# Kernel tuning notes

Measured on AMD Instinct MI355X. Metric: run time of the kernel, lower is better.

The kernel has to match this reference:

```python
import jax, jax.numpy as jnp
from jax import lax

D_MODEL = 2048
BATCH = 4
SEQ = 2048
DEPTH = 2
DEC_BATCH = 128
DEC_SEQ = 8

N_META = 16
N_AB = (DEPTH + 1) // 2
N_C = DEPTH // 2
MIX_A = D_MODEL // 2
NH_A = 4
HD_A = MIX_A // NH_A
CHUNK_A = 128
RG_W = D_MODEL // 2
RG_BLOCKS = 8
RG_BW = RG_W // RG_BLOCKS
CONV_W = 4
RG_C = 8.0
PROJ_AB = 4 * MIX_A + 2 * NH_A + 2 * RG_W
HD_C = 64
NH_C = D_MODEL // HD_C
DECAY_LORA = 96
AAA_LORA = 96
GATE_LORA = 256
D_FF = 4 * D_MODEL
LN_EPS = 1e-5
GN_EPS = 64e-5
ALPHA = (2.0 * DEPTH) ** 0.25
BETA = (8.0 * DEPTH) ** -0.25


def layer_norm(x, g, b, eps=LN_EPS):
    xf = x.astype(jnp.float32)
    mu = jnp.mean(xf, axis=-1, keepdims=True)
    var = jnp.mean(jnp.square(xf - mu), axis=-1, keepdims=True)
    return ((xf - mu) * lax.rsqrt(var + eps) * g + b).astype(x.dtype)


def sq_relu_mlp(x, w_up, w_down):
    return jnp.square(jax.nn.relu(x @ w_up)) @ w_down


def mlstm_chunk(carry, inp):
    C, n, m = carry
    q, k, v, ig, lf = inp
    L = q.shape[1]
    Fh = jnp.swapaxes(jnp.cumsum(lf, axis=1), 1, 2)
    igh = jnp.swapaxes(ig, 1, 2)
    logD = Fh[..., :, None] - Fh[..., None, :] + igh[..., None, :]
    logD = jnp.where(jnp.tril(jnp.ones((L, L), bool)), logD, -jnp.inf)
    b = Fh + m[..., None]
    m_row = jnp.maximum(b, jnp.max(logD, axis=-1))
    inter = jnp.exp(b - m_row)
    s = jnp.einsum('blhd,bmhd->bhlm', q, k) * jnp.exp(logD - m_row[..., None])
    num = jnp.einsum('bhlm,bmhd->bhld', s, v) + inter[..., None] * jnp.einsum('blhk,bhkv->bhlv', q, C)
    den = jnp.sum(s, axis=-1) + inter * jnp.einsum('blhk,bhk->bhl', q, n)
    h = num / jnp.maximum(jnp.abs(den), jnp.exp(-m_row))[..., None]
    FL = Fh[..., -1]
    wj = FL[..., None] - Fh + igh
    m_new = jnp.maximum(FL + m, jnp.max(wj, axis=-1))
    wexp = jnp.exp(wj - m_new[..., None])
    dec = jnp.exp(FL + m - m_new)
    C_new = dec[..., None, None] * C + jnp.einsum('bhl,blhk,blhv->bhkv', wexp, k, v)
    n_new = dec[..., None] * n + jnp.einsum('bhl,blhk->bhk', wexp, k)
    return (C_new, n_new, m_new), jnp.swapaxes(h, 1, 2)


def mlstm_seq(state, q, k, v, ig, lf, lead):
    B, T = q.shape[:2]
    ins = (q, k, v, ig, lf)
    if lead > 0:
        state, h_lead = mlstm_chunk(state, tuple(a[:, :lead] for a in ins))
        ins = tuple(a[:, lead:] for a in ins)
    rest = T - lead
    if rest % CHUNK_A == 0 and rest >= CHUNK_A:
        nc = rest // CHUNK_A
        split = lambda a: jnp.swapaxes(a.reshape((B, nc, CHUNK_A) + a.shape[2:]), 0, 1)
        state, h = lax.scan(mlstm_chunk, state, tuple(split(a) for a in ins))
        h = jnp.swapaxes(h, 0, 1)
        h = h.reshape((B, rest) + h.shape[3:])
    else:
        state, h = mlstm_chunk(state, ins)
    if lead > 0:
        h = jnp.concatenate([h_lead, h], axis=1)
    return state, h


def causal_conv(xb, buf, w, b):
    T = xb.shape[1]
    xp = jnp.concatenate([buf.astype(xb.dtype), xb], axis=1)
    out = b + sum(xp[:, j:j + T] * w[j] for j in range(CONV_W))
    return out, xp[:, T:]


def block_diag(x, w, b):
    xb = x.reshape(x.shape[:-1] + (RG_BLOCKS, RG_BW))
    return jnp.einsum('btni,nij->btnj', xb, w).reshape(x.shape) + b


def _lin_combine(e1, e2):
    return (e1[0] * e2[0], e2[0] * e1[1] + e2[1])


def rglru(x, h0, wa, ba, wx, bx, lam):
    r = jax.nn.sigmoid(block_diag(x, wa, ba))
    gi = jax.nn.sigmoid(block_diag(x, wx, bx))
    log_a = -RG_C * r * jax.nn.softplus(-lam.astype(jnp.float32))
    a = jnp.exp(log_a)
    u = jnp.sqrt(-jnp.expm1(2.0 * log_a)) * (gi * x)
    u = u.at[:, 0].add(a[:, 0] * h0)
    _, h = lax.associative_scan(_lin_combine, (a, u), axis=1)
    return h, h[:, -1]


def ab_mixer(x, C0, n0, m0, h0, conv0, p, i, lead):
    B, T, _ = x.shape
    z = x @ p['w_in_ab'][i]
    cuts = [MIX_A, 2 * MIX_A, 3 * MIX_A, 4 * MIX_A, 4 * MIX_A + 2 * NH_A, 4 * MIX_A + 2 * NH_A + RG_W]
    q, k, v, o, gates, xr, gr = jnp.split(z, cuts, axis=-1)
    heads = lambda t: t.astype(jnp.float32).reshape(B, T, NH_A, HD_A)
    gates = gates.astype(jnp.float32) + p['b_if_ab'][i].astype(jnp.float32)
    ig, lf = gates[..., :NH_A], jax.nn.log_sigmoid(gates[..., NH_A:])
    st0 = (C0.astype(jnp.float32), n0.astype(jnp.float32), m0.astype(jnp.float32))
    (C, n, m), hm = mlstm_seq(st0, heads(q), heads(k) * HD_A ** -0.5, heads(v), ig, lf, lead)
    mu = jnp.mean(hm, axis=-1, keepdims=True)
    var = jnp.mean(jnp.square(hm - mu), axis=-1, keepdims=True)
    hm = (hm - mu) * lax.rsqrt(var + LN_EPS) * p['mlstm_norm_g'][i].reshape(NH_A, HD_A)
    hm = hm.reshape(B, T, MIX_A) * jax.nn.sigmoid(o.astype(jnp.float32))
    xc, conv_new = causal_conv(xr, conv0, p['rg_conv_w'][i], p['rg_conv_b'][i])
    hr, h_last = rglru(xc.astype(jnp.float32), h0.astype(jnp.float32), p['rg_wa'][i], p['rg_ba'][i],
                       p['rg_wx'][i], p['rg_bx'][i], p['rg_lambda'][i])
    yr = hr * jax.nn.gelu(gr.astype(jnp.float32))
    y = jnp.concatenate([hm, yr], axis=-1).astype(x.dtype) @ p['w_out_ab'][i]
    return y.astype(x.dtype), C, n, m, h_last, conv_new


def rwkv_step(S, inp):
    r, w, k, v, a, b = inp
    sa = jnp.einsum('bhvk,bhk->bhv', S, a)
    S = S * w[:, :, None, :] + sa[..., None] * b[:, :, None, :] + v[..., None] * k[:, :, None, :]
    return S, jnp.einsum('bhvk,bhk->bhv', S, r)


def rwkv_mixer(x, S0, x_last, p, i):
    B, T, D = x.shape
    xf = x.astype(jnp.float32)
    x_prev = jnp.concatenate([x_last.astype(jnp.float32)[:, None], xf[:, :-1]], axis=1)
    xs = xf[:, :, None] + (x_prev - xf)[:, :, None] * p['rw_mu'][i]
    xr, xw, xk, xv, xa, xg = (xs[:, :, j] for j in range(6))
    r = xr @ p['rw_wr'][i]
    k = xk @ p['rw_wk'][i]
    v = xv @ p['rw_wv'][i]
    w = -jax.nn.softplus(-(p['rw_w0'][i] + jnp.tanh(xw @ p['rw_w1'][i]) @ p['rw_w2'][i])) - 0.5
    a = jax.nn.sigmoid(p['rw_a0'][i] + (xa @ p['rw_a1'][i]) @ p['rw_a2'][i])
    g = jax.nn.sigmoid(xg @ p['rw_g1'][i]) @ p['rw_g2'][i]
    heads = lambda t: t.astype(jnp.float32).reshape(B, T, NH_C, HD_C)
    kk = heads(k * p['rw_kk'][i])
    kk = kk / jnp.maximum(jnp.sqrt(jnp.sum(jnp.square(kk), axis=-1, keepdims=True)), 1e-12)
    k = k * (1.0 + (a - 1.0) * p['rw_ka'][i])
    rh, kh, vh = heads(r), heads(k), heads(v)
    seq = (rh, heads(jnp.exp(-jnp.exp(w))), kh, vh, -kk, kk * heads(a))
    S, y = lax.scan(rwkv_step, S0.astype(jnp.float32), tuple(jnp.moveaxis(t, 1, 0) for t in seq))
    y = jnp.moveaxis(y, 0, 1)
    mu = jnp.mean(y, axis=-1, keepdims=True)
    var = jnp.mean(jnp.square(y - mu), axis=-1, keepdims=True)
    yn = ((y - mu) * lax.rsqrt(var + GN_EPS)).reshape(B, T, D) * p['rw_lnx_g'][i] + p['rw_lnx_b'][i]
    bonus = jnp.sum(rh * kh * p['rw_rk'][i], axis=-1, keepdims=True) * vh
    out = ((yn + bonus.reshape(B, T, D)) * g).astype(x.dtype) @ p['rw_wo'][i]
    return out.astype(x.dtype), S, x[:, -1]


def trunk(h, states, p, lead):
    mC, mn, mm, rgh, rgc, rwS, rwx = states
    out = [[] for _ in range(7)]
    for layer in range(DEPTH):
        i = layer // 2
        if layer % 2 == 0:
            y, *new = ab_mixer(h, mC[i], mn[i], mm[i], rgh[i], rgc[i], p, i, lead)
            for lst, s in zip(out[:5], new):
                lst.append(s)
        else:
            y, *new = rwkv_mixer(h, rwS[i], rwx[i], p, i)
            for lst, s in zip(out[5:], new):
                lst.append(s)
        h = layer_norm(ALPHA * h + y, p['ln1_g'][layer], p['ln1_b'][layer])
        h = layer_norm(ALPHA * h + sq_relu_mlp(h, p['w_up'][layer], p['w_down'][layer]),
                       p['ln2_g'][layer], p['ln2_b'][layer])
    return h, [jnp.stack(lst) for lst in out]


def setup_inputs(seed: int = 0) -> dict:
    key = jax.random.key(seed)
    keys = list(jax.random.split(key, 64))
    nrm = lambda shape, scale: scale * jax.random.normal(keys.pop(), shape, jnp.float32)
    unif = lambda shape, lo, hi: jax.random.uniform(keys.pop(), shape, jnp.float32, lo, hi)
    D = D_MODEL
    s = unif((N_AB, RG_W), 0.9, 0.999) ** (1.0 / RG_C)
    return {
        'x_prompt': nrm((BATCH, SEQ, D), 1.0),
        'x_sample': nrm((DEC_BATCH, DEC_SEQ, D), 1.0),
        'state_mlstm_C': nrm((N_AB, DEC_BATCH, NH_A, HD_A, HD_A), 0.05),
        'state_mlstm_n': nrm((N_AB, DEC_BATCH, NH_A, HD_A), 0.05),
        'state_mlstm_m': nrm((N_AB, DEC_BATCH, NH_A), 1.0),
        'state_rglru_h': nrm((N_AB, DEC_BATCH, RG_W), 0.5),
        'state_rglru_conv': nrm((N_AB, DEC_BATCH, CONV_W - 1, RG_W), 1.0),
        'state_rwkv_S': nrm((N_C, DEC_BATCH, NH_C, HD_C, HD_C), 0.1),
        'state_rwkv_shift': nrm((N_C, DEC_BATCH, D), 1.0),
        'meta_tokens': nrm((N_META, D), 1.0),
        'w_in_ab': nrm((N_AB, D, PROJ_AB), D ** -0.5),
        'b_if_ab': jnp.concatenate([nrm((N_AB, NH_A), 0.1), 3.0 + unif((N_AB, NH_A), 0.0, 3.0)], axis=-1),
        'mlstm_norm_g': 1.0 + nrm((N_AB, MIX_A), 0.02),
        'rg_conv_w': nrm((N_AB, CONV_W, RG_W), CONV_W ** -0.5),
        'rg_conv_b': nrm((N_AB, RG_W), 0.02),
        'rg_wa': nrm((N_AB, RG_BLOCKS, RG_BW, RG_BW), RG_BW ** -0.5),
        'rg_ba': nrm((N_AB, RG_W), 0.02),
        'rg_wx': nrm((N_AB, RG_BLOCKS, RG_BW, RG_BW), RG_BW ** -0.5),
        'rg_bx': nrm((N_AB, RG_W), 0.02),
        'rg_lambda': jnp.log(s) - jnp.log1p(-s),
        'w_out_ab': nrm((N_AB, MIX_A + RG_W, D), (MIX_A + RG_W) ** -0.5 * BETA),
        'rw_mu': unif((N_C, 6, D), 0.0, 1.0),
        'rw_wr': nrm((N_C, D, D), D ** -0.5),
        'rw_wk': nrm((N_C, D, D), D ** -0.5),
        'rw_wv': nrm((N_C, D, D), D ** -0.5),
        'rw_wo': nrm((N_C, D, D), D ** -0.5 * BETA),
        'rw_w0': unif((N_C, D), -6.0, 0.5),
        'rw_w1': nrm((N_C, D, DECAY_LORA), D ** -0.5),
        'rw_w2': nrm((N_C, DECAY_LORA, D), 0.1 * DECAY_LORA ** -0.5),
        'rw_a0': nrm((N_C, D), 0.1),
# ... rest of the reference not shown
```

## Files before the change

### kernel.hip

```cpp
#include <hip/hip_runtime.h>
#include <cstdio>
#include <cstdint>

#define GAS __attribute__((address_space(1)))
#define LAS __attribute__((address_space(3)))
typedef unsigned short bf16_t;
typedef short bf16x8 __attribute__((ext_vector_type(8)));
typedef short s16x4 __attribute__((ext_vector_type(4)));
typedef float f32x4 __attribute__((ext_vector_type(4)));
typedef float f32x2 __attribute__((ext_vector_type(2)));
typedef unsigned u32x4 __attribute__((ext_vector_type(4)));
typedef unsigned u32x2 __attribute__((ext_vector_type(2)));

constexpr int D = 2048, NB = 4, SEQ = 2048, NMETA = 16, TP = SEQ + NMETA  , DB = 128, DS = 8;
constexpr int MPR = NB * TP  , MSA = DB * DS  , M = MPR + MSA  , MP = 9472  ;
constexpr int NHA = 4, HDA = 256, MIXA = 1024, RGW = 1024, PROJ = 6152, NZ = 6144, DFF = 8192;
constexpr int NHC = 32, HDC = 64;
constexpr float ALPHA = 1.4142135623730951f;
constexpr float LN_EPS = 1e-5f, GN_EPS = 64e-5f;
constexpr int NWAVES = 8, NTHREADS = 512;

constexpr size_t O_YP = 0, O_YS = O_YP + (size_t)NB * SEQ * D, O_PC = O_YS + (size_t)DB * DS * D, O_PN = O_PC + (size_t)NB * NHA * HDA * HDA,
                 O_PM = O_PN + (size_t)NB * NHA * HDA, O_PH = O_PM + NB * NHA, O_PCV = O_PH + (size_t)NB * RGW, O_PS = O_PCV + (size_t)NB * 3 * RGW,
                 O_PX = O_PS + (size_t)NB * NHC * HDC * HDC, O_SC = O_PX + (size_t)NB * D, O_SN = O_SC + (size_t)DB * NHA * HDA * HDA,
// ... 678 lines not shown
    const int b = __builtin_bit_cast(int, v);
    const float t0 = __builtin_bit_cast(float, __builtin_amdgcn_readlane(b, 15)), t1 = __builtin_bit_cast(float, __builtin_amdgcn_readlane(b, 31)), t2 = __builtin_bit_cast(float, __builtin_amdgcn_readlane(b, 47));
    const int q = lane >> 4;
    return v + ((q >= 1 ? t0 : 0.f) + (q >= 2 ? t1 : 0.f) + (q >= 3 ? t2 : 0.f));
}
__device__ __forceinline__ float wave_scan_max(float v, int lane) {
    v = fmaxf(v, dpp_fill<0x111>(-3e38f, v)); v = fmaxf(v, dpp_fill<0x112>(-3e38f, v)); v = fmaxf(v, dpp_fill<0x114>(-3e38f, v)); v = fmaxf(v, dpp_fill<0x118>(-3e38f, v));
    const int b = __builtin_bit_cast(int, v);
    const float t0 = __builtin_bit_cast(float, __builtin_amdgcn_readlane(b, 15)), t1 = __builtin_bit_cast(float, __builtin_amdgcn_readlane(b, 31)), t2 = __builtin_bit_cast(float, __builtin_amdgcn_readlane(b, 47));
    const int q = lane >> 4;
    return fmaxf(v, fmaxf(fmaxf(q >= 1 ? t0 : -3e38f, q >= 2 ? t1 : -3e38f), q >= 3 ? t2 : -3e38f));
}
__device__ __forceinline__ void mlstm_prompt_job(Frame& F, const Args& args, int jid) {
    using namespace ml;
    const int b = jid / (NHA * NSL), h = (jid / NSL) % NHA, sl = jid % NSL;
    const int tid = F.tid, lane = F.lane, w = F.wave, q = lane >> 4, c = lane & 15;
    LAS unsigned char* L = F.lds;
    const bf16_t* zin = (const bf16_t*)(F.ws + WS_ZIN); const float* gates = (const float*)(F.ws + WS_GATES);
    bf16_t* hm = (bf16_t*)(F.ws + WS_HM);
    const int rb = b * TP;
    for (int i = tid; i < (LO_GF - LO_VT) / 4; i += NTHREADS) ((LAS unsigned*)(L + LO_VT))[i] = 0u;
    f32x4 st[2][NVT];
#pragma unroll
    for (int a = 0; a < 2; ++a)
#pragma unroll
        for (int v = 0; v < NVT; ++v) st[a][v] = (f32x4){0.f, 0.f, 0.f, 0.f};
    float m_run = 0.f;
    float gq_i0 = -1e30f, gq_i1 = -1e30f, gq_f0 = 1e30f, gq_f1 = 1e30f, m_gate = 0.f;
#define ML_GATES_LOAD(chn_) do { const int r0n_ = ((chn_) == 0) ? 0 : 16 + 128 * ((chn_) - 1), Lcn_ = ((chn_) == 0) ? 16 : 128; const size_t gr_ = (size_t)(rb + r0n_); \
        gq_i0 = -1e30f; gq_i1 = -1e30f; gq_f0 = 1e30f; gq_f1 = 1e30f; \
        if (2 * lane < Lcn_) { gq_i0 = gates[(gr_ + 2 * lane) * 8 + h]; gq_f0 = gates[(gr_ + 2 * lane) * 8 + 4 + h]; } \
        if (2 * lane + 1 < Lcn_) { gq_i1 = gates[(gr_ + 2 * lane + 1) * 8 + h]; gq_f1 = gates[(gr_ + 2 * lane + 1) * 8 + 4 + h]; } } while (0)
#define ML_GATES_MATH(buf_) do { LAS float* gF_ = (LAS float*)(L + LO_GF + (buf_) * GATE_BLK); LAS float* gG_ = gF_ + 128; LAS float* gM_ = gF_ + 256; LAS float* sc_ = gF_ + 384; \
        const int j0 = 2 * lane, j1 = 2 * lane + 1; \
        const float lf0 = log_sigmoidf_(gq_f0), lf1 = log_sigmoidf_(gq_f1);         \
        const float ps = wave_scan_sum(lf0 + lf1, lane); \
        const float ex = ps - (lf0 + lf1); \
        const float F0 = ex + lf0, F1 = F0 + lf1; \
        const float g0 = gq_i0 - F0, g1 = gq_i1 - F1; \
        const float pm = wave_scan_max(fmaxf(g0, g1), lane); \
        const float pme = dpp_fill<0x138>(-3e38f, pm);                                \
        const float pm0 = fmaxf(pme, g0), pm1 = fmaxf(pm0, g1); \
        const float M0 = fmaxf(m_gate, pm0), M1 = fmaxf(m_gate, pm1); \
        gF_[j0] = F0; gF_[j1] = F1; gG_[j0] = g0; gG_[j1] = g1; gM_[j0] = M0; gM_[j1] = M1; \
        if (lane == 63) { sc_[0] = m_gate; sc_[1] = M1; sc_[2] = __expf(m_gate - M1); sc_[3] = F1 + M1; } \
        m_gate = __builtin_bit_cast(float, __builtin_amdgcn_readlane(__builtin_bit_cast(int, F1 + M1), 63)); } while (0)
    if (w == 0) { ML_GATES_LOAD(0); ML_GATES_MATH(0); }
    __syncthreads();
    for (int ch = 0; ch < 17; ++ch) {
        const int r0 = (ch == 0) ? 0 : 16 + 128 * (ch - 1), Lc = (ch == 0) ? 16 : 128;
        const int grow = rb + r0;
        LAS float* gF = (LAS float*)(L + LO_GF + (ch & 1) * GATE_BLK); LAS float* gG = gF + 128; LAS float* gM = gF + 256; LAS float* sc = gF + 384;
        if (w == 0 && ch + 1 < 17) ML_GATES_LOAD(ch + 1);
        const float m_old = sc[0], Mlast = sc[1], dec = sc[2], m_new = sc[3];
        {
            const int j = tid >> 2, v8 = (tid & 3) * 8;
            float vv[8];
#pragma unroll
            for (int e = 0; e < 8; ++e) vv[e] = 0.f;
            if (j < Lc) unpack8(*(const GAS u32x4*)(zin + (size_t)(grow + j) * NZ + 2048 + h * 256 + sl * SLW + v8), vv);
            const float we = __expf(gG[j] - Mlast);
#pragma unroll
            for (int e = 0; e < 8; ++e) { ((LAS bf16_t*)(L + LO_VT))[(v8 + e) * QS + j] = (bf16_t)f2bf(vv[e]); ((LAS bf16_t*)(L + LO_VW))[(v8 + e) * QS + j] = (bf16_t)f2bf(vv[e] * we); }
            if ((tid & 3) == 0) { ((LAS bf16_t*)(L + LO_VT))[SLW * QS + j] = (j < Lc) ? (bf16_t)0x3F80 : (bf16_t)0; ((LAS bf16_t*)(L + LO_VW))[SLW * QS + j] = (bf16_t)f2bf(we); }
        }
        f32x4 accS[8], accR[NVT];
#pragma unroll
        for (int i = 0; i < 8; ++i) accS[i] = (f32x4){0.f, 0.f, 0.f, 0.f};
#pragma unroll
        for (int i = 0; i < NVT; ++i) accR[i] = (f32x4){0.f, 0.f, 0.f, 0.f};
#pragma unroll
        for (int half = 0; half < 2; ++half) {
#pragma unroll
            for (int i = 0; i < 4; ++i) { const int p = tid + NTHREADS * i, row = p >> 4, c16 = p & 15;
                u32x4 qv = (u32x4){0u, 0u, 0u, 0u}, kv = (u32x4){0u, 0u, 0u, 0u};
                if (row < Lc) { const bf16_t* src = zin + (size_t)(grow + row) * NZ + h * 256 + half * 128 + c16 * 8; qv = *(const GAS u32x4*)src; kv = *(const GAS u32x4*)(src + 1024); }
                *(LAS u32x4*)(L + LO_QH + (row * QS + c16 * 8) * 2) = qv; *(LAS u32x4*)(L + LO_KH + (row * QS + c16 * 8) * 2) = kv; }
            __syncthreads();
#pragma unroll
            for (int ks = 0; ks < 4; ++ks) {
                const bf16x8 qf = ldfrag(L + LO_QH, 16 * w + c, QS, 32 * ks + 8 * q);
#pragma unroll
                for (int jt = 0; jt < 8; ++jt) if (jt <= (w | 1)) { const bf16x8 kf = ldfrag(L + LO_KH, 16 * jt + c, QS, 32 * ks + 8 * q); accS[jt] = __builtin_amdgcn_mfma_f32_16x16x32_bf16(kf, qf, accS[jt], 0, 0, 0); }
#pragma unroll
                for (int vt = 0; vt < NVT; ++vt) { const bf16x8 cf = ldfrag(L + LO_CT, 16 * vt + c, CS, half * 128 + 32 * ks + 8 * q); accR[vt] = __builtin_amdgcn_mfma_f32_16x16x32_bf16(cf, qf, accR[vt], 0, 0, 0); }
                asm volatile("" ::: "memory");
            }
#pragma unroll
            for (int vt = 0; vt < NVT; ++vt) st[half][vt] = st[half][vt] * dec;
#pragma unroll
            for (int ks = 0; ks < 4; ++ks) {
                const LAS unsigned char* kp = L + LO_KH + ((32 * ks + 8 * q + (c >> 2)) * QS + 16 * w + 4 * (c & 3)) * 2;
// ... 40 lines not shown
            const float dd = fmaxf(fabsf(den), __expf(-(Fi + Mi)));
            const float inv = 1.0f / dd;
#pragma unroll
            for (int vt = 0; vt < NVR; ++vt) {
                float hv[4];
#pragma unroll
                for (int r = 0; r < 4; ++r) hv[r] = (accN[vt][r] + inter * accR[vt][r]) * inv;
                if (i < Lc) *(GAS u32x2*)(hm + (size_t)(grow + i) * MIXA + h * 256 + sl * SLW + 16 * vt + 4 * q) = (u32x2){pk2(hv[0], hv[1]), pk2(hv[2], hv[3])};
            }
        }
        m_run = m_new;
        __syncthreads();
    }
#undef ML_GATES_LOAD
#undef ML_GATES_MATH
    float* out = F.out;
#pragma unroll
    for (int half = 0; half < 2; ++half) {
        const int dk = half * 128 + 16 * w + c;
#pragma unroll
        for (int vt = 0; vt < NVR; ++vt) *(GAS f32x4*)(out + O_PC + (((size_t)(b * NHA + h) * HDA + dk) * HDA) + sl * SLW + 16 * vt + 4 * q) = st[half][vt];
        if (sl == 0 && q == 0) out[O_PN + (size_t)(b * NHA + h) * HDA + dk] = st[half][NVR][0];
    }
    if (sl == 0 && tid == 0) out[O_PM + b * NHA + h] = m_run;
    __syncthreads();
}

__device__ __forceinline__ void mlstm_sample_job(Frame& F, const Args& args, int jid) {
    const int b = jid >> 2, h = jid & 3;
    const int tid = F.tid, lane = F.lane, w = F.wave;
    LAS float* qs = (LAS float*)(F.lds);
    LAS float* ks = qs + 2048;
    LAS float* vs = ks + 2048;
    LAS float* kw = vs + 2048;
    LAS float* sm = kw + 2048;
    LAS float* gv = sm + 128;
    LAS float* red = gv + 64;
// ... 381 lines not shown
constexpr int LDU = 24;
constexpr int O_BT = O_B, O_KT = O_K;
constexpr int O_A = O_U;
static_assert(O_A + TB * LD * 4 <= O_WC, "rwkv temp alias");
static_assert(O_ENDL <= RING_BYTES, "rwkv chunk lds");
template <int K> __device__ __forceinline__ f32x4 mm(f32x4 acc, const LAS float* pa, int sak, const LAS float* pb, int sbk) {
    float a[K / 4], b[K / 4];
#pragma unroll
    for (int s4 = 0; s4 < K / 4; ++s4) { a[s4] = pa[4 * s4 * sak]; b[s4] = pb[4 * s4 * sbk]; }
    __builtin_amdgcn_sched_barrier(0);
#pragma unroll
    for (int s4 = 0; s4 < K / 4; ++s4) acc = __builtin_amdgcn_mfma_f32_16x16x4f32(a[s4], b[s4], acc, 0, 0, 0);
    return acc;
}
}
template <bool PUB, bool BAT = false>
__device__ __forceinline__ void rwkv_job_c(Frame& F, const Args& args, int rowbase, int T, int h, const float* S0, float* Sout, unsigned* prog = nullptr, size_t sstride = 0) {
    using namespace rwc;
    const int tid = F.tid, lane = F.lane, w = F.wave, q0 = lane >> 4, c0 = lane & 15;
    LAS unsigned char* L = F.lds;
    LAS float* Wl = (LAS float*)(L + O_W); LAS float* Al = (LAS float*)(L + O_A); LAS float* Bl = (LAS float*)(L + O_B); LAS float* Kl = (LAS float*)(L + O_K);
    LAS bf16_t* Bb = (LAS bf16_t*)(L + O_BB); LAS bf16_t* Kb = (LAS bf16_t*)(L + O_KB); LAS bf16_t* BTb = (LAS bf16_t*)(L + O_BT); LAS bf16_t* KTb = (LAS bf16_t*)(L + O_KT); LAS bf16_t* VTb = (LAS bf16_t*)(L + O_VT); LAS bf16_t* UTb = (LAS bf16_t*)(L + O_UT); LAS bf16_t* LKb = (LAS bf16_t*)(L + O_LK); LAS bf16_t* Tbb = (LAS bf16_t*)(L + O_TB); LAS float* Vl = (LAS float*)(L + O_V); LAS bf16_t* Sb = (LAS bf16_t*)(L + O_SB); LAS bf16_t* Ab = (LAS bf16_t*)(L + O_AB); LAS bf16_t* Rb = (LAS bf16_t*)(L + O_RB); LAS float* UL = (LAS float*)(L + O_U);
    LAS float* GL = (LAS float*)(L + O_G); LAS float* TL = (LAS float*)(L + O_T); LAS float* WCl = (LAS float*)(L + O_WC); LAS float* CBl = (LAS float*)(L + O_CB);
    LAS float* Yl = Wl;
    const bf16_t* rb = (const bf16_t*)(F.ws + WS_RKV); const bf16_t* kb = rb + (size_t)MP * D; const bf16_t* vb = kb + (size_t)MP * D;
    const float* wd = (const float*)(F.ws + WS_WDEC); const bf16_t* ab = (const bf16_t*)(F.ws + WS_AG); const bf16_t* gb = (const bf16_t*)(F.ws + WS_GG);
    bf16_t* ycat = (bf16_t*)(F.ws + WS_YCAT);
    const int rt = w >> 1, kh = w & 1;
    f32x4 st[2];
#pragma unroll
    for (int e = 0; e < 2; ++e)
#pragma unroll
        for (int r = 0; r < 4; ++r) st[e][r] = S0 ? S0[(size_t)(16 * rt + 4 * q0 + r) * 64 + 16 * (2 * kh + e) + c0] : 0.f;
    const int tt = tid >> 3, part = tid & 7, hk = h * 64 + 8 * part;
    float ckk[8], cka[8], crk[8], clg[8], clb[8];
#pragma unroll
    for (int e = 0; e < 8; ++e) { ckk[e] = args.in[I_KK][hk + e]; cka[e] = args.in[I_KA][hk + e]; crk[e] = args.in[I_RK][hk + e]; clg[e] = args.in[I_LNXG][hk + e]; clb[e] = args.in[I_LNXB][hk + e]; }
    u32x4 q_r = (u32x4){0u, 0u, 0u, 0u}, q_k = q_r, q_v = q_r, q_a = q_r, q_g = q_r; f32x4 q_w0 = (f32x4){0.f, 0.f, 0.f, 0.f}, q_w1 = q_w0;
#define RW_PREFETCH(tb_) do { if (BAT ? ((tb_) == 0 && (tt & 15) < DS) : ((tb_) + tt < T)) { const size_t row_ = BAT ? (size_t)(rowbase + (tt >> 4) * DS + (tt & 15)) : (size_t)(rowbase + (tb_) + tt); \
        q_r = *(const GAS u32x4*)(rb + row_ * D + hk); q_k = *(const GAS u32x4*)(kb + row_ * D + hk); q_v = *(const GAS u32x4*)(vb + row_ * D + hk); q_a = *(const GAS u32x4*)(ab + row_ * D + hk); \
        q_g = *(const GAS u32x4*)(gb + row_ * D + hk); q_w0 = *(const GAS f32x4*)(wd + row_ * D + hk); q_w1 = *(const GAS f32x4*)(wd + row_ * D + hk + 4); } } while (0)
    RW_PREFETCH(0);
    for (int tb = 0; tb < T; tb += TB) {
        int q = q0, c = c0; asm volatile("" : "+v"(q), "+v"(c));
        const int nvt = (T - tb) < TB ? (T - tb) : TB;
        const int nch = (nvt + 15) >> 4;
        __syncthreads();
        float gcur[8];
        {
            const int o = tt * LD + 8 * part;
            if (BAT ? ((tt & 15) < DS) : (tt < nvt)) {
                float r[8], k[8], v[8], a[8], wv[8];
                unpack8(q_r, r); unpack8(q_k, k); unpack8(q_v, v); unpack8(q_a, a); unpack8(q_g, gcur);
#pragma unroll
                for (int e = 0; e < 4; ++e) { wv[e] = q_w0[e]; wv[4 + e] = q_w1[e]; }
                float kkv[8], ss = 0.f, cb = 0.f, kp2[8];
#pragma unroll
                for (int e = 0; e < 8; ++e) { kkv[e] = k[e] * ckk[e]; ss += kkv[e] * kkv[e]; kp2[e] = k[e] * (1.0f + (a[e] - 1.0f) * cka[e]); cb += r[e] * kp2[e] * crk[e]; }
                ss += __shfl_xor(ss, 1); ss += __shfl_xor(ss, 2); ss += __shfl_xor(ss, 4);
                cb += __shfl_xor(cb, 1); cb += __shfl_xor(cb, 2); cb += __shfl_xor(cb, 4);
                const float inv = 1.0f / fmaxf(sqrtf(ss), 1e-12f);
#pragma unroll
                for (int e = 0; e < 8; ++e) { const float kk = kkv[e] * inv; Wl[o + e] = wv[e]; Al[o + e] = -kk; Bl[o + e] = kk * a[e]; Kl[o + e] = kp2[e]; Vl[o + e] = v[e]; }
                *(LAS u32x4*)(Rb + tt * LDB + 8 * part) = q_r;
                if (part == 0) CBl[tt] = cb;
            } else {
#pragma unroll
                for (int e = 0; e < 8; ++e) { Wl[o + e] = 1.f; Al[o + e] = 0.f; Bl[o + e] = 0.f; Kl[o + e] = 0.f; Vl[o + e] = 0.f; gcur[e] = 0.f; }
                *(LAS u32x4*)(Rb + tt * LDB + 8 * part) = (u32x4){0u, 0u, 0u, 0u};
            }
        }
        RW_PREFETCH(tb + TB);
        __syncthreads();
        {
            const int kk_ = tid & 63, sg_ = tid >> 6;
// ... 28 lines not shown
            const int gc = w >> 1, mt = w & 1; const int t0 = 16 * gc;
            const LAS bf16_t* pa = (mt ? Rb : Ab) + (t0 + c) * LDB + 8 * q;
            const bf16x8 a0 = *(const LAS bf16x8*)pa, a1 = *(const LAS bf16x8*)(pa + 32);
#pragma unroll
            for (int nt = 0; nt < 2; ++nt) {
                const LAS bf16_t* pb = (nt ? Kb : Bb) + (t0 + c) * LDB + 8 * q;
                const bf16x8 b0 = *(const LAS bf16x8*)pb, b1 = *(const LAS bf16x8*)(pb + 32);
                f32x4 g = __builtin_amdgcn_mfma_f32_16x16x32_bf16(a0, b0, (f32x4){0.f, 0.f, 0.f, 0.f}, 0, 0, 0);
                g = __builtin_amdgcn_mfma_f32_16x16x32_bf16(a1, b1, g, 0, 0, 0);
#pragma unroll
                for (int r = 0; r < 4; ++r) { const int t = 4 * q + r; const bool keep = mt ? (c <= t) : (c < t); const float gv = keep ? g[r] : 0.f;
                    if (mt) ((LAS bf16_t*)(GL + gc * 32 * LDG + (16 + t) * LDG))[16 * nt + c] = (bf16_t)f2bf(gv);
                    else { GL[gc * 32 * LDG + t * LDG + 16 * nt + c] = gv; if (nt == 1) LKb[(gc * 16 + t) * LDK + c] = (bf16_t)f2bf(gv); } }
            }
        }
        __syncthreads();
        if (w == 0) {
            float tr[16];
            const LAS float* Lg = GL + q * 32 * LDG;
#pragma unroll
            for (int t = 0; t < 16; ++t) { float acc = (t == c) ? 1.f : 0.f;
#pragma unroll
                for (int i = 0; i < t; ++i) acc += Lg[t * LDG + i] * tr[i];
                tr[t] = acc; TL[q * 16 * LDT + t * LDT + c] = acc; Tbb[(q * 16 + t) * LDK + c] = (bf16_t)f2bf(acc); }
        }
#pragma unroll
        for (int e = 0; e < 2; ++e)
#pragma unroll
            for (int r = 0; r < 4; ++r) Sb[(16 * rt + 4 * q + r) * LDB + 16 * (2 * kh + e) + c] = (bf16_t)f2bf(st[e][r]);
        if (PUB) asm volatile("s_waitcnt vmcnt(0)" ::: "memory");
        __syncthreads();
        if (PUB && tid == 0 && tb > 0) __hip_atomic_store(prog, (unsigned)tb, __ATOMIC_RELAXED, __HIP_MEMORY_SCOPE_AGENT);
        for (int ch = 0; ch < nch; ++ch) {
            const int t0 = 16 * ch;
            const int xm = w >> 2, nt = w & 3;
            f32x4 x;
            {
                const LAS bf16_t* xa = (xm ? Rb : Ab) + (t0 + c) * LDB + 8 * q; const LAS bf16_t* xs = Sb + (16 * nt + c) * LDB + 8 * q;
                const bf16x8 a0 = *(const LAS bf16x8*)xa, a1 = *(const LAS bf16x8*)(xa + 32), s0 = *(const LAS bf16x8*)xs, s1 = *(const LAS bf16x8*)(xs + 32);
                x = __builtin_amdgcn_mfma_f32_16x16x32_bf16(a0, s0, (f32x4){0.f, 0.f, 0.f, 0.f}, 0, 0, 0);
                x = __builtin_amdgcn_mfma_f32_16x16x32_bf16(a1, s1, x, 0, 0, 0);
            }
            const LAS float* Gc = GL + ch * 32 * LDG;
            if (xm == 0) {
                typedef short s16x4_t __attribute__((ext_vector_type(4)));
                const s16x4_t lkf = *(const LAS s16x4_t*)(LKb + (ch * 16 + c) * LDK + 4 * q), vtf = *(const LAS s16x4_t*)(VTb + (16 * nt + c) * LDB + t0 + 4 * q);
                const s16x4_t tbf = *(const LAS s16x4_t*)(Tbb + (ch * 16 + c) * LDK + 4 * q);
                x = __builtin_amdgcn_mfma_f32_16x16x16bf16_1k(lkf, vtf, x, 0, 0, 0);
                const unsigned rh0 = pk2(x[0], x[1]), rh1 = pk2(x[2], x[3]);
                const s16x4_t rhf = __builtin_bit_cast(s16x4_t, (u32x2){rh0, rh1});
                f32x4 u = __builtin_amdgcn_mfma_f32_16x16x16bf16_1k(tbf, rhf, (f32x4){0.f, 0.f, 0.f, 0.f}, 0, 0, 0);
                *(LAS u32x2*)(UTb + (16 * nt + c) * LDU + 4 * q) = (u32x2){pk2(u[0], u[1]), pk2(u[2], u[3])};
            }
            __syncthreads();
            if (xm == 1) {
                typedef short s16x4_t __attribute__((ext_vector_type(4)));
                const LAS bf16_t* mrow = (const LAS bf16_t*)(Gc + (16 + c) * LDG) + 4 * q;
                const s16x4_t mbf = *(const LAS s16x4_t*)mrow, mkf = *(const LAS s16x4_t*)(mrow + 16);
                const s16x4_t utf = *(const LAS s16x4_t*)(UTb + (16 * nt + c) * LDU + 4 * q), vtf = *(const LAS s16x4_t*)(VTb + (16 * nt + c) * LDB + t0 + 4 * q);
                x = __builtin_amdgcn_mfma_f32_16x16x16bf16_1k(mbf, utf, x, 0, 0, 0);
                x = __builtin_amdgcn_mfma_f32_16x16x16bf16_1k(mkf, vtf, x, 0, 0, 0);
#pragma unroll
                for (int r = 0; r < 4; ++r) Yl[(t0 + 4 * q + r) * LD + 16 * nt + c] = x[r];
            }
            {
                const LAS bf16_t* pf = (q < 2) ? UTb + (16 * rt + c) * LDU + 8 * q : VTb + (16 * rt + c) * LDB + t0 + 8 * (q - 2);
                const bf16x8 uvf = *(const LAS bf16x8*)pf;
#pragma unroll
                for (int e = 0; e < 2; ++e) {
                    const int kt = 2 * kh + e;
                    const LAS bf16_t* ps = (q < 2) ? BTb + (16 * kt + c) * LDB + t0 + 8 * q : KTb + (16 * kt + c) * LDB + t0 + 8 * (q - 2);
                    const bf16x8 bkf = *(const LAS bf16x8*)ps;
                    st[e] = __builtin_amdgcn_mfma_f32_16x16x32_bf16(uvf, bkf, st[e], 0, 0, 0);
                    const float wcv = WCl[ch * 64 + 16 * kt + c];
                    st[e] = st[e] * wcv;
                }
            }
            if (BAT) {
#pragma unroll
                for (int e = 0; e < 2; ++e)
#pragma unroll
                    for (int r = 0; r < 4; ++r) Sout[(size_t)ch * sstride + (size_t)(16 * rt + 4 * q + r) * 64 + 16 * (2 * kh + e) + c] = st[e][r];
                if (ch + 1 < nch) {
#pragma unroll
                    for (int e = 0; e < 2; ++e)
#pragma unroll
                        for (int r = 0; r < 4; ++r) st[e][r] = S0[(size_t)(ch + 1) * sstride + (size_t)(16 * rt + 4 * q + r) * 64 + 16 * (2 * kh + e) + c];
                }
            }
            if (ch + 1 < nch) {
#pragma unroll
                for (int e = 0; e < 2; ++e)
#pragma unroll
                    for (int r = 0; r < 4; ++r) Sb[(16 * rt + 4 * q + r) * LDB + 16 * (2 * kh + e) + c] = (bf16_t)f2bf(st[e][r]);
            }
            __syncthreads();
        }
        if (BAT ? ((tt & 15) < DS) : (tt < nvt)) {
            const size_t row = BAT ? (size_t)(rowbase + (tt >> 4) * DS + (tt & 15)) : (size_t)(rowbase + tb + tt);
            float y[8]; float s = 0.f;
#pragma unroll
            for (int e = 0; e < 8; ++e) { y[e] = Yl[tt * LD + 8 * part + e]; s += y[e]; }
            s += __shfl_xor(s, 1); s += __shfl_xor(s, 2); s += __shfl_xor(s, 4);
            const float mu = s * (1.f / 64.f); float s2 = 0.f;
#pragma unroll
            for (int e = 0; e < 8; ++e) { y[e] -= mu; s2 += y[e] * y[e]; }
            s2 += __shfl_xor(s2, 1); s2 += __shfl_xor(s2, 2); s2 += __shfl_xor(s2, 4);
            const float rstd = 1.0f / sqrtf(s2 * (1.f / 64.f) + GN_EPS);
            float o[8];
            const float cb = CBl[tt];
#pragma unroll
            for (int e = 0; e < 8; ++e) o[e] = (y[e] * rstd * clg[e] + clb[e] + cb * Vl[tt * LD + 8 * part + e]) * gcur[e];
            if (PUB) { const u32x4 yv = pack8(o); const bf16_t* yp = ycat + row * D + hk; asm volatile("global_store_dwordx4 %0, %1, off sc1" :: "v"(yp), "v"(yv) : "memory"); }
            else *(GAS u32x4*)(ycat + row * D + hk) = pack8(o);
        }
    }
#undef RW_PREFETCH
    if (!BAT)
#pragma unroll
    for (int e = 0; e < 2; ++e)
#pragma unroll
        for (int r = 0; r < 4; ++r) Sout[(size_t)(16 * rt + 4 * q0 + r) * 64 + 16 * (2 * kh + e) + c0] = st[e][r];
    if (PUB) asm volatile("s_waitcnt vmcnt(0)" ::: "memory");
    __syncthreads();
    if (PUB && tid == 0) __hip_atomic_store(prog, (unsigned)T, __ATOMIC_RELAXED, __HIP_MEMORY_SCOPE_AGENT);
}
__global__ void __launch_bounds__(NTHREADS, 2) mega_fwd(Args args) {
    extern __shared__ __attribute__((aligned(16))) unsigned char lds_raw[];
    Frame F;
    F.lds = (LAS unsigned char*)lds_raw;
    F.out = args.out; F.ws = args.ws;
    F.tid = threadIdx.x; F.lane = F.tid & 63; F.wave = __builtin_amdgcn_readfirstlane(F.tid >> 6);
    F.G = gridDim.x; { const int bx = blockIdx.x; const int vcu = (F.G % 8 == 0) ? (bx % 8) * (F.G / 8) + bx / 8 : bx; F.gw = vcu * NWAVES + F.wave; }
    F.NGW = F.G * NWAVES;
    volatile LAS unsigned* MISC = (volatile LAS unsigned*)(F.lds + MISC_OFF);
    for (int u = F.tid; u < (LDS_BYTES - LDSCTL_OFF) / 4; u += NTHREADS) ((LAS unsigned*)(F.lds + LDSCTL_OFF))[u] = 0u;
    __syncthreads();
// ... 5 lines not shown
#endif
#define IN(k) (((PHASE_MASK >> (k)) & 1u) && lo <= (k) && (k) < hi)
#define SEAM(k) do { if (IN(k) && IN((k) + 1)) xcd_barrier(bar); } while (0)
#ifndef DUP_MASK
#define DUP_MASK 0u
#endif
#define RUNPH(k, ...) if (IN(k)) { __VA_ARGS__; if ((DUP_MASK >> (k)) & 1u) { xcd_barrier(bar); __VA_ARGS__; } }

    const int vcu = F.gw >> 3;
    unsigned char* ws = F.ws;
    RUNPH(0, { p0_prologue(F, args); __syncthreads(); p0_rows(F, args); })
    SEAM(0);
    RUNPH(1, pg8::gemm_phase<1u << pg8::EM_BF16>(F.lds, c_ph[0], ws, args.in[I_W0], args.in[I_A0], F.G, (int)blockIdx.x, ctl + CW_SPLIT + 1 * 256, MISC + 16);)
    SEAM(1);
    RUNPH(2, {    \
        if (vcu < 128) { mlstm_prompt_job(F, args, vcu); } \
        else { for (int j = vcu - 128; j < 384; j += 128) { if (j < 128) rglru_job(F, args, 0, j >> 5, (j >> 2) & 7, j & 3); else { const int k = j - 128; rglru_job(F, args, 1, k >> 5, (k >> 2) & 7, k & 3); } } \
               for (int j = vcu - 128; j < DB * NHA; j += 128) mlstm_sample_job(F, args, j); } \
    })
    SEAM(2);
    RUNPH(3, headnorm_pass(F, args);)
    SEAM(3);
    RUNPH(4, { pg8::gemm_phase<1u << pg8::EM_RESID>(F.lds, c_ph[1], ws, args.in[I_W0], args.in[I_A0], F.G, (int)blockIdx.x, ctl + CW_SPLIT + 4 * 256, MISC + 16); \
        constexpr int BUSY4 = ((MP / 256) * (D / 256) - 256) * 4;       \
        if ((int)blockIdx.x >= BUSY4) { Frame F2 = F; F2.gw = ((int)blockIdx.x - BUSY4) * NWAVES + F.wave; F2.NGW = (F.G - BUSY4) * NWAVES; int cursor = 0; convert_wup(F2, args, 0, cursor, (LAS float*)(F.lds + F.wave * 16896)); } })
    SEAM(4);
    RUNPH(5, ln_pass(F, (const bf16_t*)(ws + WS_ZRES), args.in[I_LN1G], args.in[I_LN1B], (bf16_t*)(ws + WS_HA));)
    SEAM(5);
    RUNPH(6, { pg8::gemm_phase<1u << pg8::EM_RELU2>(F.lds, c_ph[2], ws, args.in[I_W0], args.in[I_A0], F.G, (int)blockIdx.x, ctl + CW_SPLIT + 6 * 256, MISC + 16); \
        constexpr int BUSY6 = (MP / 256) * (DFF / 256) - 4 * 256;       \
        if ((int)blockIdx.x >= BUSY6) { Frame F2 = F; F2.gw = ((int)blockIdx.x - BUSY6) * NWAVES + F.wave; F2.NGW = (F.G - BUSY6) * NWAVES; int cursor = 0; convert_wdn(F2, args, 0, cursor, (LAS float*)(F.lds + F.wave * 16896)); } })
    SEAM(6);
    RUNPH(7, { pg8::gemm_phase<1u << pg8::EM_RESID>(F.lds, c_ph[3], ws, args.in[I_W0], args.in[I_A0], F.G, (int)blockIdx.x, ctl + CW_SPLIT + 7 * 256, MISC + 16); \
// ... 58 lines not shown
```

Before: 2.506 ms.

## Prefetch mLSTM q/k/v registers, restructure RWKV chunk loop, rebalance phase-2 jobs

Measured after the change: 2.420 ms. -3.4%, faster.

```diff
diff --git a/kernel.hip b/kernel.hip
--- a/kernel.hip
+++ b/kernel.hip
@@ -716,7 +716,7 @@
 __device__ __forceinline__ void mlstm_prompt_job(Frame& F, const Args& args, int jid) {
     using namespace ml;
     const int b = jid / (NHA * NSL), h = (jid / NSL) % NHA, sl = jid % NSL;
-    const int tid = F.tid, lane = F.lane, w = F.wave, q = lane >> 4, c = lane & 15;
+    const int tid = F.tid, lane = F.lane, w = F.wave, q0_ = lane >> 4, c0_ = lane & 15;
     LAS unsigned char* L = F.lds;
     const bf16_t* zin = (const bf16_t*)(F.ws + WS_ZIN); const float* gates = (const float*)(F.ws + WS_GATES);
     bf16_t* hm = (bf16_t*)(F.ws + WS_HM);
@@ -747,9 +747,17 @@
         gF_[j0] = F0; gF_[j1] = F1; gG_[j0] = g0; gG_[j1] = g1; gM_[j0] = M0; gM_[j1] = M1; \
         if (lane == 63) { sc_[0] = m_gate; sc_[1] = M1; sc_[2] = __expf(m_gate - M1); sc_[3] = F1 + M1; } \
         m_gate = __builtin_bit_cast(float, __builtin_amdgcn_readlane(__builtin_bit_cast(int, F1 + M1), 63)); } while (0)
+    u32x4 pq[4], pk[4], pv = (u32x4){0u, 0u, 0u, 0u};
+#define ML_QK_LOAD(chn_, half_) do { const int r0n_ = ((chn_) == 0) ? 0 : 16 + 128 * ((chn_) - 1), Lcn_ = ((chn_) == 0) ? 16 : 128; \
+        _Pragma("unroll") for (int i = 0; i < 4; ++i) { const int p = tid + NTHREADS * i, row = p >> 4, c16 = p & 15; pq[i] = (u32x4){0u, 0u, 0u, 0u}; pk[i] = (u32x4){0u, 0u, 0u, 0u}; \
+            if (row < Lcn_) { const bf16_t* src = zin + (size_t)(rb + r0n_ + row) * NZ + h * 256 + (half_) * 128 + c16 * 8; pq[i] = *(const GAS u32x4*)src; pk[i] = *(const GAS u32x4*)(src + 1024); } } } while (0)
+#define ML_V_LOAD(chn_) do { const int r0n_ = ((chn_) == 0) ? 0 : 16 + 128 * ((chn_) - 1), Lcn_ = ((chn_) == 0) ? 16 : 128; pv = (u32x4){0u, 0u, 0u, 0u}; \
+        if ((tid >> 2) < Lcn_) pv = *(const GAS u32x4*)(zin + (size_t)(rb + r0n_ + (tid >> 2)) * NZ + 2048 + h * 256 + sl * SLW + (tid & 3) * 8); } while (0)
+    ML_V_LOAD(0); ML_QK_LOAD(0, 0);
     if (w == 0) { ML_GATES_LOAD(0); ML_GATES_MATH(0); }
     __syncthreads();
     for (int ch = 0; ch < 17; ++ch) {
+        int q = q0_, c = c0_; asm volatile("" : "+v"(q), "+v"(c));
         const int r0 = (ch == 0) ? 0 : 16 + 128 * (ch - 1), Lc = (ch == 0) ? 16 : 128;
         const int grow = rb + r0;
         LAS float* gF = (LAS float*)(L + LO_GF + (ch & 1) * GATE_BLK); LAS float* gG = gF + 128; LAS float* gM = gF + 256; LAS float* sc = gF + 384;
@@ -760,7 +768,8 @@
             float vv[8];
 #pragma unroll
             for (int e = 0; e < 8; ++e) vv[e] = 0.f;
-            if (j < Lc) unpack8(*(const GAS u32x4*)(zin + (size_t)(grow + j) * NZ + 2048 + h * 256 + sl * SLW + v8), vv);
+            if (j < Lc) unpack8(pv, vv);
+            if (ch + 1 < 17) ML_V_LOAD(ch + 1);
             const float we = __expf(gG[j] - Mlast);
 #pragma unroll
             for (int e = 0; e < 8; ++e) { ((LAS bf16_t*)(L + LO_VT))[(v8 + e) * QS + j] = (bf16_t)f2bf(vv[e]); ((LAS bf16_t*)(L + LO_VW))[(v8 + e) * QS + j] = (bf16_t)f2bf(vv[e] * we); }
@@ -775,9 +784,8 @@
         for (int half = 0; half < 2; ++half) {
 #pragma unroll
             for (int i = 0; i < 4; ++i) { const int p = tid + NTHREADS * i, row = p >> 4, c16 = p & 15;
-                u32x4 qv = (u32x4){0u, 0u, 0u, 0u}, kv = (u32x4){0u, 0u, 0u, 0u};
-                if (row < Lc) { const bf16_t* src = zin + (size_t)(grow + row) * NZ + h * 256 + half * 128 + c16 * 8; qv = *(const GAS u32x4*)src; kv = *(const GAS u32x4*)(src + 1024); }
-                *(LAS u32x4*)(L + LO_QH + (row * QS + c16 * 8) * 2) = qv; *(LAS u32x4*)(L + LO_KH + (row * QS + c16 * 8) * 2) = kv; }
+                *(LAS u32x4*)(L + LO_QH + (row * QS + c16 * 8) * 2) = pq[i]; *(LAS u32x4*)(L + LO_KH + (row * QS + c16 * 8) * 2) = pk[i]; }
+            if (half == 0) ML_QK_LOAD(ch, 1); else if (ch + 1 < 17) ML_QK_LOAD(ch + 1, 0);
             __syncthreads();
 #pragma unroll
             for (int ks = 0; ks < 4; ++ks) {
@@ -848,13 +856,15 @@
     }
 #undef ML_GATES_LOAD
 #undef ML_GATES_MATH
+#undef ML_QK_LOAD
+#undef ML_V_LOAD
     float* out = F.out;
 #pragma unroll
     for (int half = 0; half < 2; ++half) {
-        const int dk = half * 128 + 16 * w + c;
-#pragma unroll
-        for (int vt = 0; vt < NVR; ++vt) *(GAS f32x4*)(out + O_PC + (((size_t)(b * NHA + h) * HDA + dk) * HDA) + sl * SLW + 16 * vt + 4 * q) = st[half][vt];
-        if (sl == 0 && q == 0) out[O_PN + (size_t)(b * NHA + h) * HDA + dk] = st[half][NVR][0];
+        const int dk = half * 128 + 16 * w + c0_;
+#pragma unroll
+        for (int vt = 0; vt < NVR; ++vt) *(GAS f32x4*)(out + O_PC + (((size_t)(b * NHA + h) * HDA + dk) * HDA) + sl * SLW + 16 * vt + 4 * q0_) = st[half][vt];
+        if (sl == 0 && q0_ == 0) out[O_PN + (size_t)(b * NHA + h) * HDA + dk] = st[half][NVR][0];
     }
     if (sl == 0 && tid == 0) out[O_PM + b * NHA + h] = m_run;
     __syncthreads();
@@ -1266,6 +1276,7 @@
     return acc;
 }
 }
+__device__ __forceinline__ float rw_sum8(float v) { v += dppf<0xB1>(v); v += dppf<0x4E>(v); v += dppf<0x141>(v); return v; }
 template <bool PUB, bool BAT = false>
 __device__ __forceinline__ void rwkv_job_c(Frame& F, const Args& args, int rowbase, int T, int h, const float* S0, float* Sout, unsigned* prog = nullptr, size_t sstride = 0) {
     using namespace rwc;
@@ -1278,12 +1289,9 @@
     const bf16_t* rb = (const bf16_t*)(F.ws + WS_RKV); const bf16_t* kb = rb + (size_t)MP * D; const bf16_t* vb = kb + (size_t)MP * D;
     const float* wd = (const float*)(F.ws + WS_WDEC); const bf16_t* ab = (const bf16_t*)(F.ws + WS_AG); const bf16_t* gb = (const bf16_t*)(F.ws + WS_GG);
     bf16_t* ycat = (bf16_t*)(F.ws + WS_YCAT);
-    const int rt = w >> 1, kh = w & 1;
-    f32x4 st[2];
-#pragma unroll
-    for (int e = 0; e < 2; ++e)
-#pragma unroll
-        for (int r = 0; r < 4; ++r) st[e][r] = S0 ? S0[(size_t)(16 * rt + 4 * q0 + r) * 64 + 16 * (2 * kh + e) + c0] : 0.f;
+    f32x4 st[4];
+#pragma unroll
+    for (int kt = 0; kt < 4; ++kt) st[kt] = (S0 && w < 4) ? *(const GAS f32x4*)(S0 + (size_t)(16 * w + c0) * 64 + 16 * kt + 4 * q0) : (f32x4){0.f, 0.f, 0.f, 0.f};
     const int tt = tid >> 3, part = tid & 7, hk = h * 64 + 8 * part;
     float ckk[8], cka[8], crk[8], clg[8], clb[8];
 #pragma unroll
@@ -1309,8 +1317,8 @@
                 float kkv[8], ss = 0.f, cb = 0.f, kp2[8];
 #pragma unroll
                 for (int e = 0; e < 8; ++e) { kkv[e] = k[e] * ckk[e]; ss += kkv[e] * kkv[e]; kp2[e] = k[e] * (1.0f + (a[e] - 1.0f) * cka[e]); cb += r[e] * kp2[e] * crk[e]; }
-                ss += __shfl_xor(ss, 1); ss += __shfl_xor(ss, 2); ss += __shfl_xor(ss, 4);
-                cb += __shfl_xor(cb, 1); cb += __shfl_xor(cb, 2); cb += __shfl_xor(cb, 4);
+                ss = rw_sum8(ss);
+                cb = rw_sum8(cb);
                 const float inv = 1.0f / fmaxf(sqrtf(ss), 1e-12f);
 #pragma unroll
                 for (int e = 0; e < 8; ++e) { const float kk = kkv[e] * inv; Wl[o + e] = wv[e]; Al[o + e] = -kk; Bl[o + e] = kk * a[e]; Kl[o + e] = kp2[e]; Vl[o + e] = v[e]; }
@@ -1369,98 +1377,73 @@
                     else { GL[gc * 32 * LDG + t * LDG + 16 * nt + c] = gv; if (nt == 1) LKb[(gc * 16 + t) * LDK + c] = (bf16_t)f2bf(gv); } }
             }
         }
-        __syncthreads();
-        if (w == 0) {
+        if ((w & 1) == 0 && q == 0) {
+            const int gc = w >> 1;
             float tr[16];
-            const LAS float* Lg = GL + q * 32 * LDG;
+            const LAS float* Lg = GL + gc * 32 * LDG;
 #pragma unroll
             for (int t = 0; t < 16; ++t) { float acc = (t == c) ? 1.f : 0.f;
 #pragma unroll
                 for (int i = 0; i < t; ++i) acc += Lg[t * LDG + i] * tr[i];
-                tr[t] = acc; TL[q * 16 * LDT + t * LDT + c] = acc; Tbb[(q * 16 + t) * LDK + c] = (bf16_t)f2bf(acc); }
-        }
-#pragma unroll
-        for (int e = 0; e < 2; ++e)
-#pragma unroll
-            for (int r = 0; r < 4; ++r) Sb[(16 * rt + 4 * q + r) * LDB + 16 * (2 * kh + e) + c] = (bf16_t)f2bf(st[e][r]);
+                tr[t] = acc; Tbb[(gc * 16 + t) * LDK + c] = (bf16_t)f2bf(acc); }
+        }
         if (PUB) asm volatile("s_waitcnt vmcnt(0)" ::: "memory");
         __syncthreads();
         if (PUB && tid == 0 && tb > 0) __hip_atomic_store(prog, (unsigned)tb, __ATOMIC_RELAXED, __HIP_MEMORY_SCOPE_AGENT);
-        for (int ch = 0; ch < nch; ++ch) {
-            const int t0 = 16 * ch;
-            const int xm = w >> 2, nt = w & 3;
-            f32x4 x;
-            {
-                const LAS bf16_t* xa = (xm ? Rb : Ab) + (t0 + c) * LDB + 8 * q; const LAS bf16_t* xs = Sb + (16 * nt + c) * LDB + 8 * q;
-                const bf16x8 a0 = *(const LAS bf16x8*)xa, a1 = *(const LAS bf16x8*)(xa + 32), s0 = *(const LAS bf16x8*)xs, s1 = *(const LAS bf16x8*)(xs + 32);
-                x = __builtin_amdgcn_mfma_f32_16x16x32_bf16(a0, s0, (f32x4){0.f, 0.f, 0.f, 0.f}, 0, 0, 0);
-                x = __builtin_amdgcn_mfma_f32_16x16x32_bf16(a1, s1, x, 0, 0, 0);
-            }
-            const LAS float* Gc = GL + ch * 32 * LDG;
-            if (xm == 0) {
-                typedef short s16x4_t __attribute__((ext_vector_type(4)));
-                const s16x4_t lkf = *(const LAS s16x4_t*)(LKb + (ch * 16 + c) * LDK + 4 * q), vtf = *(const LAS s16x4_t*)(VTb + (16 * nt + c) * LDB + t0 + 4 * q);
+        if (w < 4) {
+            typedef short s16x4_t __attribute__((ext_vector_type(4)));
+            for (int ch = 0; ch < nch; ++ch) {
+                const int t0 = 16 * ch;
+                const LAS float* Gc = GL + ch * 32 * LDG;
+                const s16x4_t lkf = *(const LAS s16x4_t*)(LKb + (ch * 16 + c) * LDK + 4 * q), vtf = *(const LAS s16x4_t*)(VTb + (16 * w + c) * LDB + t0 + 4 * q);
                 const s16x4_t tbf = *(const LAS s16x4_t*)(Tbb + (ch * 16 + c) * LDK + 4 * q);
-                x = __builtin_amdgcn_mfma_f32_16x16x16bf16_1k(lkf, vtf, x, 0, 0, 0);
-                const unsigned rh0 = pk2(x[0], x[1]), rh1 = pk2(x[2], x[3]);
-                const s16x4_t rhf = __builtin_bit_cast(s16x4_t, (u32x2){rh0, rh1});
-                f32x4 u = __builtin_amdgcn_mfma_f32_16x16x16bf16_1k(tbf, rhf, (f32x4){0.f, 0.f, 0.f, 0.f}, 0, 0, 0);
-                *(LAS u32x2*)(UTb + (16 * nt + c) * LDU + 4 * q) = (u32x2){pk2(u[0], u[1]), pk2(u[2], u[3])};
-            }
-            __syncthreads();
-            if (xm == 1) {
-                typedef short s16x4_t __attribute__((ext_vector_type(4)));
                 const LAS bf16_t* mrow = (const LAS bf16_t*)(Gc + (16 + c) * LDG) + 4 * q;
                 const s16x4_t mbf = *(const LAS s16x4_t*)mrow, mkf = *(const LAS s16x4_t*)(mrow + 16);
-                const s16x4_t utf = *(const LAS s16x4_t*)(UTb + (16 * nt + c) * LDU + 4 * q), vtf = *(const LAS s16x4_t*)(VTb + (16 * nt + c) * LDB + t0 + 4 * q);
-                x = __builtin_amdgcn_mfma_f32_16x16x16bf16_1k(mbf, utf, x, 0, 0, 0);
-                x = __builtin_amdgcn_mfma_f32_16x16x16bf16_1k(mkf, vtf, x, 0, 0, 0);
-#pragma unroll
-                for (int r = 0; r < 4; ++r) Yl[(t0 + 4 * q + r) * LD + 16 * nt + c] = x[r];
-            }
-            {
-                const LAS bf16_t* pf = (q < 2) ? UTb + (16 * rt + c) * LDU + 8 * q : VTb + (16 * rt + c) * LDB + t0 + 8 * (q - 2);
-                const bf16x8 uvf = *(const LAS bf16x8*)pf;
-#pragma unroll
-                for (int e = 0; e < 2; ++e) {
-                    const int kt = 2 * kh + e;
-                    const LAS bf16_t* ps = (q < 2) ? BTb + (16 * kt + c) * LDB + t0 + 8 * q : KTb + (16 * kt + c) * LDB + t0 + 8 * (q - 2);
-                    const bf16x8 bkf = *(const LAS bf16x8*)ps;
-                    st[e] = __builtin_amdgcn_mfma_f32_16x16x32_bf16(uvf, bkf, st[e], 0, 0, 0);
-                    const float wcv = WCl[ch * 64 + 16 * kt + c];
-                    st[e] = st[e] * wcv;
+                f32x4 xa = (f32x4){0.f, 0.f, 0.f, 0.f}, xr = (f32x4){0.f, 0.f, 0.f, 0.f};
+#pragma unroll
+                for (int kt = 0; kt < 4; ++kt) {
+                    const s16x4_t sf = __builtin_bit_cast(s16x4_t, (u32x2){pk2(st[kt][0], st[kt][1]), pk2(st[kt][2], st[kt][3])});
+                    const s16x4_t af = *(const LAS s16x4_t*)(Ab + (t0 + c) * LDB + 16 * kt + 4 * q), rf = *(const LAS s16x4_t*)(Rb + (t0 + c) * LDB + 16 * kt + 4 * q);
+                    xa = __builtin_amdgcn_mfma_f32_16x16x16bf16_1k(af, sf, xa, 0, 0, 0);
+                    xr = __builtin_amdgcn_mfma_f32_16x16x16bf16_1k(rf, sf, xr, 0, 0, 0);
                 }
-            }
-            if (BAT) {
-#pragma unroll
-                for (int e = 0; e < 2; ++e)
-#pragma unroll
-                    for (int r = 0; r < 4; ++r) Sout[(size_t)ch * sstride + (size_t)(16 * rt + 4 * q + r) * 64 + 16 * (2 * kh + e) + c] = st[e][r];
-                if (ch + 1 < nch) {
-#pragma unroll
-                    for (int e = 0; e < 2; ++e)
-#pragma unroll
-                        for (int r = 0; r < 4; ++r) st[e][r] = S0[(size_t)(ch + 1) * sstride + (size_t)(16 * rt + 4 * q + r) * 64 + 16 * (2 * kh + e) + c];
+                xa = __builtin_amdgcn_mfma_f32_16x16x16bf16_1k(lkf, vtf, xa, 0, 0, 0);
+                const s16x4_t rhf = __builtin_bit_cast(s16x4_t, (u32x2){pk2(xa[0], xa[1]), pk2(xa[2], xa[3])});
+                const f32x4 u = __builtin_amdgcn_mfma_f32_16x16x16bf16_1k(tbf, rhf, (f32x4){0.f, 0.f, 0.f, 0.f}, 0, 0, 0);
+                const s16x4_t uf = __builtin_bit_cast(s16x4_t, (u32x2){pk2(u[0], u[1]), pk2(u[2], u[3])});
+                xr = __builtin_amdgcn_mfma_f32_16x16x16bf16_1k(mbf, uf, xr, 0, 0, 0);
+                xr = __builtin_amdgcn_mfma_f32_16x16x16bf16_1k(mkf, vtf, xr, 0, 0, 0);
+#pragma unroll
+                for (int r = 0; r < 4; ++r) Yl[(t0 + 4 * q + r) * LD + 16 * w + c] = xr[r];
+#pragma unroll
+                for (int kt = 0; kt < 4; ++kt) {
+                    const s16x4_t bf_ = *(const LAS s16x4_t*)(BTb + (16 * kt + c) * LDB + t0 + 4 * q), kf_ = *(const LAS s16x4_t*)(KTb + (16 * kt + c) * LDB + t0 + 4 * q);
+                    st[kt] = __builtin_amdgcn_mfma_f32_16x16x16bf16_1k(bf_, uf, st[kt], 0, 0, 0);
+                    st[kt] = __builtin_amdgcn_mfma_f32_16x16x16bf16_1k(kf_, vtf, st[kt], 0, 0, 0);
+                    const f32x4 wcv = *(const LAS f32x4*)(WCl + ch * 64 + 16 * kt + 4 * q);
+                    st[kt] = st[kt] * wcv;
                 }
-            }
-            if (ch + 1 < nch) {
-#pragma unroll
-                for (int e = 0; e < 2; ++e)
-#pragma unroll
-                    for (int r = 0; r < 4; ++r) Sb[(16 * rt + 4 * q + r) * LDB + 16 * (2 * kh + e) + c] = (bf16_t)f2bf(st[e][r]);
-            }
-            __syncthreads();
-        }
+                if (BAT) {
+#pragma unroll
+                    for (int kt = 0; kt < 4; ++kt) *(GAS f32x4*)(Sout + (size_t)ch * sstride + (size_t)(16 * w + c) * 64 + 16 * kt + 4 * q) = st[kt];
+                    if (ch + 1 < nch) {
+#pragma unroll
+                        for (int kt = 0; kt < 4; ++kt) st[kt] = *(const GAS f32x4*)(S0 + (size_t)(ch + 1) * sstride + (size_t)(16 * w + c) * 64 + 16 * kt + 4 * q);
+                    }
+                }
+            }
+        }
+        __syncthreads();
         if (BAT ? ((tt & 15) < DS) : (tt < nvt)) {
             const size_t row = BAT ? (size_t)(rowbase + (tt >> 4) * DS + (tt & 15)) : (size_t)(rowbase + tb + tt);
             float y[8]; float s = 0.f;
 #pragma unroll
             for (int e = 0; e < 8; ++e) { y[e] = Yl[tt * LD + 8 * part + e]; s += y[e]; }
-            s += __shfl_xor(s, 1); s += __shfl_xor(s, 2); s += __shfl_xor(s, 4);
+            s = rw_sum8(s);
             const float mu = s * (1.f / 64.f); float s2 = 0.f;
 #pragma unroll
             for (int e = 0; e < 8; ++e) { y[e] -= mu; s2 += y[e] * y[e]; }
-            s2 += __shfl_xor(s2, 1); s2 += __shfl_xor(s2, 2); s2 += __shfl_xor(s2, 4);
+            s2 = rw_sum8(s2);
             const float rstd = 1.0f / sqrtf(s2 * (1.f / 64.f) + GN_EPS);
             float o[8];
             const float cb = CBl[tt];
@@ -1471,11 +1454,10 @@
         }
     }
 #undef RW_PREFETCH
-    if (!BAT)
-#pragma unroll
-    for (int e = 0; e < 2; ++e)
-#pragma unroll
-        for (int r = 0; r < 4; ++r) Sout[(size_t)(16 * rt + 4 * q0 + r) * 64 + 16 * (2 * kh + e) + c0] = st[e][r];
+    if (!BAT && w < 4) {
+#pragma unroll
+        for (int kt = 0; kt < 4; ++kt) *(GAS f32x4*)(Sout + (size_t)(16 * w + c0) * 64 + 16 * kt + 4 * q0) = st[kt];
+    }
     if (PUB) asm volatile("s_waitcnt vmcnt(0)" ::: "memory");
     __syncthreads();
     if (PUB && tid == 0) __hip_atomic_store(prog, (unsigned)T, __ATOMIC_RELAXED, __HIP_MEMORY_SCOPE_AGENT);
@@ -1511,9 +1493,10 @@
     RUNPH(1, pg8::gemm_phase<1u << pg8::EM_BF16>(F.lds, c_ph[0], ws, args.in[I_W0], args.in[I_A0], F.G, (int)blockIdx.x, ctl + CW_SPLIT + 1 * 256, MISC + 16);)
     SEAM(1);
     RUNPH(2, {    \
-        if (vcu < 128) { mlstm_prompt_job(F, args, vcu); } \
+        constexpr int SMP_A = 128;       \
+        if (vcu < 128) { mlstm_prompt_job(F, args, vcu); for (int j = DB * NHA - SMP_A + vcu; j < DB * NHA; j += 128) mlstm_sample_job(F, args, j); } \
         else { for (int j = vcu - 128; j < 384; j += 128) { if (j < 128) rglru_job(F, args, 0, j >> 5, (j >> 2) & 7, j & 3); else { const int k = j - 128; rglru_job(F, args, 1, k >> 5, (k >> 2) & 7, k & 3); } } \
-               for (int j = vcu - 128; j < DB * NHA; j += 128) mlstm_sample_job(F, args, j); } \
+               for (int j = vcu - 128; j < DB * NHA - SMP_A; j += 128) mlstm_sample_job(F, args, j); } \
     })
     SEAM(2);
     RUNPH(3, headnorm_pass(F, args);)
```
